# Performance work log

Measured on AMD Instinct MI355X. Metric: run time of the kernel, lower is better.

Reference implementation:

```python
"""Hybrid decoder block: parallel gated token mixers (short gated conv + forgetting attention)
merged by per-channel sigmoid gates, followed by a gated ConvFFN channel mixer. Every
sub-layer is pre-RMSNorm'd and adaLN-modulated (shift, scale, gate) by a per-sequence
conditioning vector c.

Inputs:  x (BATCH, SEQ, D_MODEL) float32, c (BATCH, D_MODEL) float32, per-layer weights
         stacked on a leading DEPTH axis.
Output:  (BATCH, SEQ, D_MODEL) float32.
"""
import jax, jax.numpy as jnp
from jax import lax
import numpy as np

D_MODEL = 1024
BATCH = 2
SEQ = 8192
DEPTH = 1

N_HEADS = 8
HEAD_DIM = 64
ATTN_WIDTH = N_HEADS * HEAD_DIM
CONV_WIDTH = D_MODEL // 2
CONV_K = 3
FFN_CONV_K = 3
D_FF = 2816
Q_BLOCK = 128
N_MOD = 6
RMS_EPS = 1e-6
NEG_INF = -1e30
IN_SPLITS = [CONV_WIDTH, CONV_WIDTH, CONV_WIDTH,
             ATTN_WIDTH, ATTN_WIDTH, ATTN_WIDTH,
             N_HEADS,
             D_MODEL, D_MODEL]
IN_WIDTH = sum(IN_SPLITS)
IN_OFFSETS = list(np.cumsum(IN_SPLITS)[:-1])


def rmsnorm(x, g):
    xf = x.astype(jnp.float32)
    inv = lax.rsqrt(jnp.mean(xf * xf, axis=-1, keepdims=True) + RMS_EPS)
    return (xf * inv).astype(x.dtype) * g


def causal_dwconv(u, w):
    """Causal depthwise conv over positions. u: (B,S,C), w: (K,C); w[K-1] hits position t."""
    K = w.shape[0]
    S = u.shape[1]
    up = jnp.pad(u, ((0, 0), (K - 1, 0), (0, 0)))
    out = up[:, 0:S, :] * w[0]
    for k in range(1, K):
        out = out + up[:, k:k + S, :] * w[k]
    return out


def forgetting_attention(q, k, v, log_f):
    """FoX attention. q,k,v: (B,S,H,hd); log_f: (B,S,H) float32 log forget gates.
    logit[t,s] = q_t.k_s/sqrt(hd) + F[t] - F[s], F = cumsum(log f); causal s <= t.
    Swept over 128-query blocks."""
    B, S, H, hd = q.shape
    nb = S // Q_BLOCK
    scale = 1.0 / np.sqrt(hd)
    F = jnp.cumsum(log_f, axis=1)
    qb = q.reshape(B, nb, Q_BLOCK, H, hd).transpose(1, 0, 3, 2, 4)
    Fq = F.reshape(B, nb, Q_BLOCK, H).transpose(1, 0, 3, 2)
    kh = k.transpose(0, 2, 1, 3)
    vh = v.transpose(0, 2, 1, 3)
    Fk = F.transpose(0, 2, 1)
    kpos = jnp.arange(S)

    def one_block(args):
        i, qi, Fqi = args
        qpos = i * Q_BLOCK + jnp.arange(Q_BLOCK)
        s = jnp.einsum('bhqd,bhkd->bhqk', qi, kh).astype(jnp.float32) * scale
        s = s + (Fqi[..., None] - Fk[:, :, None, :])
        s = jnp.where(kpos[None, :] <= qpos[:, None], s, NEG_INF)
        p = jax.nn.softmax(s, axis=-1)
        return jnp.einsum('bhqk,bhkd->bhqd', p.astype(vh.dtype), vh)

    o = lax.map(one_block, (jnp.arange(nb), qb, Fq))
    return o.transpose(1, 0, 3, 2, 4).reshape(B, S, H * hd)


def setup_inputs(seed: int = 0) -> dict:
    key = jax.random.key(seed)
    ks = jax.random.split(key, 17)
    L = DEPTH

    def nrm(k, shape, s):
        return jax.random.normal(k, shape, jnp.float32) * s

    return {
        "x": nrm(ks[0], (BATCH, SEQ, D_MODEL), 1.0),
        "c": nrm(ks[1], (BATCH, D_MODEL), 1.0),
        "w_ada": nrm(ks[2], (L, D_MODEL, N_MOD * D_MODEL), 0.5 * D_MODEL ** -0.5),
        "b_ada": nrm(ks[3], (L, N_MOD * D_MODEL), 0.02),
        "norm1_g": 1.0 + nrm(ks[4], (L, D_MODEL), 0.02),
        "w_in": nrm(ks[5], (L, D_MODEL, IN_WIDTH), D_MODEL ** -0.5),
        "b_f": 3.0 + nrm(ks[6], (L, N_HEADS), 0.5),
        "conv_a_w": nrm(ks[7], (L, CONV_K, CONV_WIDTH), CONV_K ** -0.5),
        "q_norm_g": 1.0 + nrm(ks[8], (L, HEAD_DIM), 0.02),
        "k_norm_g": 1.0 + nrm(ks[9], (L, HEAD_DIM), 0.02),
        "w_branch_a": nrm(ks[10], (L, CONV_WIDTH, D_MODEL), CONV_WIDTH ** -0.5),
        "w_branch_b": nrm(ks[11], (L, ATTN_WIDTH, D_MODEL), ATTN_WIDTH ** -0.5),
        "w_out": nrm(ks[12], (L, D_MODEL, D_MODEL), D_MODEL ** -0.5),
        "norm2_g": 1.0 + nrm(ks[13], (L, D_MODEL), 0.02),
        "w_up": nrm(ks[14], (L, D_MODEL, 2 * D_FF), D_MODEL ** -0.5),
        "conv_ffn_w": nrm(ks[15], (L, FFN_CONV_K, 2 * D_FF), FFN_CONV_K ** -0.5),
        "w_down": nrm(ks[16], (L, D_FF, D_MODEL), D_FF ** -0.5),
    }


def reference(x, c, w_ada, b_ada, norm1_g, w_in, b_f, conv_a_w, q_norm_g, k_norm_g,
              w_branch_a, w_branch_b, w_out, norm2_g, w_up, conv_ffn_w, w_down):
    B, S, _ = x.shape
    for l in range(DEPTH):
        mod = jnp.einsum('bd,de->be', jax.nn.silu(c), w_ada[l]) + b_ada[l]
        sh1, sc1, g1, sh2, sc2, g2 = jnp.split(mod, N_MOD, axis=-1)

        h = rmsnorm(x, norm1_g[l]) * (1.0 + sc1[:, None, :]) + sh1[:, None, :]
        proj = jnp.einsum('bsd,de->bse', h, w_in[l])
        cb, cc, cv, q, k, v, f_logit, ga, gb = jnp.split(proj, IN_OFFSETS, axis=-1)

        ya = cb * causal_dwconv(cc * cv, conv_a_w[l])

        q = rmsnorm(q.reshape(B, S, N_HEADS, HEAD_DIM), q_norm_g[l])
        k = rmsnorm(k.reshape(B, S, N_HEADS, HEAD_DIM), k_norm_g[l])
        v = v.reshape(B, S, N_HEADS, HEAD_DIM)
        log_f = jax.nn.log_sigmoid((f_logit + b_f[l]).astype(jnp.float32))
        yb = forgetting_attention(q, k, v, log_f)

        ya = jnp.einsum('bsc,cd->bsd', ya, w_branch_a[l])
        yb = jnp.einsum('bsc,cd->bsd', yb, w_branch_b[l])
        merged = jax.nn.sigmoid(ga) * ya + jax.nn.sigmoid(gb) * yb
        mix = jnp.einsum('bsd,de->bse', merged, w_out[l])
        x = x + g1[:, None, :] * mix

        h2 = rmsnorm(x, norm2_g[l]) * (1.0 + sc2[:, None, :]) + sh2[:, None, :]
        u = jnp.einsum('bsd,df->bsf', h2, w_up[l])
        u = causal_dwconv(u, conv_ffn_w[l])
        gate, val = jnp.split(u, 2, axis=-1)
        ff = jnp.einsum('bsf,fd->bsd', jax.nn.silu(gate) * val, w_down[l])
        x = x + g2[:, None, :] * ff
    return x
```

## Files before the change

### kernel.hip

```cpp
#include <hip/hip_runtime.h>
#include <cstdio>
#include <cstdint>
#include <hip/hip_cooperative_groups.h>
namespace pg8 {
#define PG8_LAS __attribute__((address_space(3)))
typedef unsigned short bf16_t;
typedef short bf16x8 __attribute__((ext_vector_type(8)));
typedef float f32x4 __attribute__((ext_vector_type(4)));
typedef unsigned u32x4 __attribute__((ext_vector_type(4)));
constexpr int BM = 256, BK = 64, HALF = 128, HTB = HALF * BK * 2  , STAGE_BYTES = 8 * HTB, NXCD = 8, WGM = 8;

__host__ __device__ __forceinline__ int lds_byte(int r, int c) { const int st = (r >> 4) * 2 + (c >> 5), rr = r & 15, cc = c & 31, ob = rr * 64 + cc * 2; return st * 1024 + (ob ^ (((ob >> 9) & 1) << 5)); }
__host__ __device__ __forceinline__ void stage_rc(int b, int& R, int& C) { const int st = b / 1024, sb = b % 1024, swz = sb ^ (((sb >> 9) & 1) << 5); R = (st >> 1) * 16 + swz / 64; C = (st & 1) * 32 + (swz % 64) / 2; }
__host__ __device__ __forceinline__ int perm32(int rho) { const int n = rho >> 4, i = rho & 15; return 8 * (i >> 2) + 4 * n + (i & 3); }

template <class E, class = void> struct epi_wants_sched { static constexpr bool value = false; };
template <class E> struct epi_wants_sched<E, decltype((void)E::SCHED)> { static constexpr bool value = true; };
struct Unit { int pm, pn; };
struct Gemm { const bf16_t* A; const bf16_t* Bt; int M, N, K; };

struct StaticOrder {
    int nM, nN, nwg, G, c;
    __host__ __device__ void init(int M, int N, int G_, int c_) { nM = M / BM; nN = N / BM; nwg = nM * nN; G = G_; c = c_; }
    __host__ __device__ bool next(int i, Unit& u) const {
        const long L = (long)i * G + c; if (L >= nwg) return false;
        int wgid = (int)L; { const int q = nwg / NXCD, r = nwg % NXCD, xcd = wgid % NXCD, off = wgid / NXCD; wgid = (xcd < r ? xcd * (q + 1) : r * (q + 1) + (xcd - r) * q) + off; }
        const int nig = WGM * nN, gid = wgid / nig, fm = gid * WGM, gsz = (nM - fm) < WGM ? (nM - fm) : WGM;
        u.pm = fm + ((wgid % nig) % gsz); u.pn = (wgid % nig) / gsz; return true;
    }
    __device__ __forceinline__ void a_ready(const Unit&) const {}
    __device__ __forceinline__ void done(const Unit&) const {}
    __host__ __device__ __forceinline__ int arow(const Unit& u) const { return u.pm * BM; }
};
struct HaloOrder : StaticOrder {
    static constexpr int SEQR = 8192, NT_ = 33;
    __host__ __device__ void init(int nseq, int N, int G_, int c_) { nM = nseq * NT_; nN = N / BM; nwg = nM * nN; G = G_; c = c_; }
    __host__ __device__ __forceinline__ int arow(const Unit& u) const { const int b = u.pm / NT_, j = u.pm % NT_; const int st = 254 * j; return b * SEQR + (st < SEQR - 256 ? st : SEQR - 256); }
    __host__ __device__ __forceinline__ int rlo(const Unit& u) const { const int j = u.pm % NT_; return j == 0 ? 0 : (j < NT_ - 1 ? 2 : (254 * (NT_ - 2) + 256) - (SEQR - 256)); }
};

__device__ __forceinline__ unsigned cvt_pk_bf16(float lo, float hi) { unsigned r; asm volatile("v_cvt_pk_bf16_f32 %0, %1, %2" : "=v"(r) : "v"(lo), "v"(hi)); return r; }
typedef float f32x2 __attribute__((ext_vector_type(2)));
__device__ __forceinline__ f32x2 gelu_pk(f32x2 v) {
    const f32x2 av = __builtin_elementwise_abs(v), d = av * 0.2316418882f + 1.0f;
    f32x2 t; t.x = __builtin_amdgcn_rcpf(d.x); t.y = __builtin_amdgcn_rcpf(d.y);
    f32x2 q = t * 0.5307027145f + (-0.7265760135f); q = q * t + 0.7107068705f; q = q * t + (-0.142248368f); q = q * t + 0.127414796f; q = q * t;
    const f32x2 s = (v * v) * (-0.72134752044f);
    f32x2 e; e.x = __builtin_amdgcn_exp2f(s.x); e.y = __builtin_amdgcn_exp2f(s.y);
    const f32x2 m = v * (q * e), r = v - m;
    f32x2 o; o.x = v.x < 0.f ? m.x : r.x; o.y = v.y < 0.f ? m.y : r.y; return o;
}

template <int ACT  > struct EpiBf16 {
    static constexpr bool PERM = true, AFTER_DRAIN = false, MID = false; static_assert(ACT == 0 || ACT == 1, "EpiBf16: ACT is 0 (none) or 1 (gelu_pk)");
    bf16_t* O; int ldc; const float* bias; int split_cols; size_t split_stride; float scale0;
    __device__ __forceinline__ void operator()(const f32x4 (&acc)[2][2][4][2], const Unit& u, int wr, int wc, int fr, int fq) const {
        const int row0 = u.pm * BM + wr * 64 + fr; int colt = u.pn * BM; bf16_t* base = O;
        float sc = 1.f; if (split_cols) { const int t = colt / split_cols; base += (size_t)t * split_stride; colt -= t * split_cols; if (t == 0) sc = scale0; }
        const int col0 = colt + wc * 32 + 8 * fq, bcol0 = u.pn * BM + wc * 32 + 8 * fq;
        f32x4 bv[2][2];
#pragma unroll
        for (int bj = 0; bj < 2; ++bj)
#pragma unroll
            for (int n = 0; n < 2; ++n) bv[bj][n] = bias ? *(const f32x4*)(bias + bcol0 + bj * HALF + 4 * n) : (f32x4){0.f, 0.f, 0.f, 0.f};
#pragma unroll
        for (int ai = 0; ai < 2; ++ai)
#pragma unroll
            for (int m = 0; m < 4; ++m) { bf16_t* rowp = base + (size_t)(row0 + ai * HALF + m * 16) * ldc + col0;
#pragma unroll
                for (int bj = 0; bj < 2; ++bj) { f32x4 v0 = acc[ai][bj][m][0] + bv[bj][0], v1 = acc[ai][bj][m][1] + bv[bj][1];
                    if (ACT == 1) { f32x2 a = gelu_pk((f32x2){v0[0], v0[1]}), b = gelu_pk((f32x2){v0[2], v0[3]}), c = gelu_pk((f32x2){v1[0], v1[1]}), d = gelu_pk((f32x2){v1[2], v1[3]});
                        v0 = (f32x4){a.x, a.y, b.x, b.y}; v1 = (f32x4){c.x, c.y, d.x, d.y}; }
                    v0 = v0 * sc; v1 = v1 * sc; u32x4 w; w.x = cvt_pk_bf16(v0[0], v0[1]); w.y = cvt_pk_bf16(v0[2], v0[3]); w.z = cvt_pk_bf16(v1[0], v1[1]); w.w = cvt_pk_bf16(v1[2], v1[3]);
                    *(u32x4*)(rowp + bj * HALF) = w; } }
    }
};
__device__ __forceinline__ float bf_lo(unsigned w) { return __uint_as_float(w << 16); }
__device__ __forceinline__ float bf_hi(unsigned w) { return __uint_as_float(w & 0xffff0000u); }
__device__ __forceinline__ float sigmoidf_(float x) { return __builtin_amdgcn_rcpf(1.0f + __expf(-x)); }
struct EpiIn {
    static constexpr bool PERM = true, AFTER_DRAIN = false, MID = false;
    bf16_t* CB; size_t st16, offGA, st32; const float* qg; long kdelta; float c2, eps;
    __device__ __forceinline__ void operator()(const f32x4 (&acc)[2][2][4][2], const Unit& u, int wr, int wc, int fr, int fq) const {
        const int pn = u.pn, row0 = u.pm * BM + wr * 64 + fr;
        if (pn >= 6 && pn < 10) {
            const bool isq = pn < 8; bf16_t* base = CB + (size_t)(pn >> 1) * st16; const float* g = qg + (isq ? 0L : kdelta); const float sc = isq ? c2 : 1.f;
            const int hcol = ((pn & 1) * 4 + wc) * 64;
            f32x4 gv[2][2];
#pragma unroll
            for (int bj = 0; bj < 2; ++bj)
#pragma unroll
                for (int n = 0; n < 2; ++n) gv[bj][n] = *(const f32x4*)(g + 32 * bj + 8 * fq + 4 * n);
#pragma unroll
            for (int ai = 0; ai < 2; ++ai)
#pragma unroll
                for (int m = 0; m < 4; ++m) {
                    float ss = 0.f;
#pragma unroll
                    for (int bj = 0; bj < 2; ++bj)
#pragma unroll
                        for (int n = 0; n < 2; ++n) { const f32x4 x = acc[ai][bj][m][n]; ss += (x[0] * x[0] + x[1] * x[1]) + (x[2] * x[2] + x[3] * x[3]); }
                    ss += __shfl_xor(ss, 16); ss += __shfl_xor(ss, 32);
                    const float inv = __builtin_amdgcn_rsqf(ss * (1.0f / 64.0f) + eps) * sc;
                    bf16_t* rowp = base + (size_t)(row0 + ai * HALF + m * 16) * 512 + hcol + 8 * fq;
#pragma unroll
                    for (int bj = 0; bj < 2; ++bj) { const f32x4 v0 = acc[ai][bj][m][0] * inv * gv[bj][0], v1 = acc[ai][bj][m][1] * inv * gv[bj][1];
                        u32x4 w; w.x = cvt_pk_bf16(v0[0], v0[1]); w.y = cvt_pk_bf16(v0[2], v0[3]); w.z = cvt_pk_bf16(v1[0], v1[1]); w.w = cvt_pk_bf16(v1[2], v1[3]);
                        *(u32x4*)(rowp + 32 * bj) = w; }
                }
        } else {
            if (pn >= 12) {
                bf16_t* rb = CB + offGA; bf16_t* sb = rb + st32; const int colg = (pn - 12) * HALF + wc * 32 + 8 * fq;
#pragma unroll
                for (int ai = 0; ai < 2; ++ai)
#pragma unroll
                    for (int m = 0; m < 4; ++m) { const size_t off = (size_t)(row0 + ai * HALF + m * 16) * 1024 + colg; f32x4 rr[2], sg[2];
#pragma unroll
                        for (int n = 0; n < 2; ++n)
#pragma unroll
                            for (int i = 0; i < 4; ++i) { const float ea = __expf(-acc[ai][0][m][n][i]), eb = __expf(-acc[ai][1][m][n][i]); const float sgb = __builtin_amdgcn_rcpf(1.0f + eb);
                                sg[n][i] = sgb; rr[n][i] = (1.0f + eb) * __builtin_amdgcn_rcpf(1.0f + ea); }
                        u32x4 w; w.x = cvt_pk_bf16(rr[0][0], rr[0][1]); w.y = cvt_pk_bf16(rr[0][2], rr[0][3]); w.z = cvt_pk_bf16(rr[1][0], rr[1][1]); w.w = cvt_pk_bf16(rr[1][2], rr[1][3]);
                        *(u32x4*)(rb + off) = w;
                        w.x = cvt_pk_bf16(sg[0][0], sg[0][1]); w.y = cvt_pk_bf16(sg[0][2], sg[0][3]); w.z = cvt_pk_bf16(sg[1][0], sg[1][1]); w.w = cvt_pk_bf16(sg[1][2], sg[1][3]);
                        *(u32x4*)(sb + off) = w; }
                return;
            }
            bf16_t* base; int ldc, colt; const bool sig = false;
            { base = CB + (size_t)(pn >> 1) * st16; ldc = 512; colt = (pn & 1) * 256; }
            const int col0 = colt + wc * 32 + 8 * fq;
#pragma unroll
            for (int ai = 0; ai < 2; ++ai)
#pragma unroll
                for (int m = 0; m < 4; ++m) { bf16_t* rowp = base + (size_t)(row0 + ai * HALF + m * 16) * ldc + col0;
#pragma unroll
                    for (int bj = 0; bj < 2; ++bj) { f32x4 v0 = acc[ai][bj][m][0], v1 = acc[ai][bj][m][1];
                        if (sig) { v0 = (f32x4){sigmoidf_(v0[0]), sigmoidf_(v0[1]), sigmoidf_(v0[2]), sigmoidf_(v0[3])}; v1 = (f32x4){sigmoidf_(v1[0]), sigmoidf_(v1[1]), sigmoidf_(v1[2]), sigmoidf_(v1[3])}; }
                        u32x4 w; w.x = cvt_pk_bf16(v0[0], v0[1]); w.y = cvt_pk_bf16(v0[2], v0[3]); w.z = cvt_pk_bf16(v1[0], v1[1]); w.w = cvt_pk_bf16(v1[2], v1[3]);
                        *(u32x4*)(rowp + bj * HALF) = w; } }
        }
    }
};
struct EpiMerged {
    static constexpr bool PERM = true, AFTER_DRAIN = false, MID = true;
    const bf16_t *GA, *GB; bf16_t* O;
    __device__ __forceinline__ void mid(f32x4 (&acc)[2][2][4][2], const Unit& u, int wr, int wc, int fr, int fq) const {
        int row0 = u.pm * BM + wr * 64 + fr, col0 = u.pn * BM + wc * 32 + 8 * fq;
        asm volatile("" : "+v"(row0), "+v"(col0));
#pragma unroll
        for (int ai = 0; ai < 2; ++ai)
#pragma unroll
            for (int m = 0; m < 4; ++m) { const size_t off = (size_t)(row0 + ai * HALF + m * 16) * 1024 + col0;
#pragma unroll
                for (int bj = 0; bj < 2; ++bj) { const u32x4 a = __builtin_nontemporal_load((const u32x4*)(GA + off + bj * HALF));
                    acc[ai][bj][m][0] *= (f32x4){bf_lo(a.x), bf_hi(a.x), bf_lo(a.y), bf_hi(a.y)}; acc[ai][bj][m][1] *= (f32x4){bf_lo(a.z), bf_hi(a.z), bf_lo(a.w), bf_hi(a.w)}; asm volatile("" ::: "memory"); } }
    }
    __device__ __forceinline__ void operator()(const f32x4 (&acc)[2][2][4][2], const Unit& u, int wr, int wc, int fr, int fq) const {
        const int row0 = u.pm * BM + wr * 64 + fr, col0 = u.pn * BM + wc * 32 + 8 * fq;
#pragma unroll
        for (int ai = 0; ai < 2; ++ai)
#pragma unroll
            for (int m = 0; m < 4; ++m) { const size_t off = (size_t)(row0 + ai * HALF + m * 16) * 1024 + col0;
#pragma unroll
                for (int bj = 0; bj < 2; ++bj) { const u32x4 b = *(const u32x4*)(GB + off + bj * HALF);
                    const f32x4 v0 = acc[ai][bj][m][0] * (f32x4){bf_lo(b.x), bf_hi(b.x), bf_lo(b.y), bf_hi(b.y)}, v1 = acc[ai][bj][m][1] * (f32x4){bf_lo(b.z), bf_hi(b.z), bf_lo(b.w), bf_hi(b.w)};
                    u32x4 w; w.x = cvt_pk_bf16(v0[0], v0[1]); w.y = cvt_pk_bf16(v0[2], v0[3]); w.z = cvt_pk_bf16(v1[0], v1[1]); w.w = cvt_pk_bf16(v1[2], v1[3]);
                    *(u32x4*)(O + off + bj * HALF) = w; asm volatile("" ::: "memory"); } }
    }
};
template <bool NORM> struct EpiRes {
    static constexpr bool PERM = true, AFTER_DRAIN = false, MID = false;
    const float* base; float* out; const float* gacc; const float* gbias; int rows_per_batch, gstride;
    bf16_t* xn; const float* ng; const float* scacc; const float* scbias; float* ssq; bf16_t* x1b;
    __device__ __forceinline__ void operator()(const f32x4 (&acc)[2][2][4][2], const Unit& u, int wr, int wc, int fr, int fq) const {
        const int b = (u.pm * BM) / rows_per_batch, row0 = u.pm * BM + wr * 64 + fr, col0 = u.pn * BM + wc * 32 + 8 * fq;
        f32x4 gv[2][2], av[2][2];
#pragma unroll
        for (int bj = 0; bj < 2; ++bj)
#pragma unroll
            for (int n = 0; n < 2; ++n) { const int c = col0 + bj * HALF + n * 4;
                gv[bj][n] = *(const f32x4*)(gacc + (size_t)b * gstride + c) + *(const f32x4*)(gbias + c);
                if (NORM) av[bj][n] = *(const f32x4*)(ng + c) * (*(const f32x4*)(scacc + (size_t)b * gstride + c) + *(const f32x4*)(scbias + c) + 1.0f); }
#pragma unroll
        for (int ai = 0; ai < 2; ++ai)
#pragma unroll
            for (int m = 0; m < 4; ++m) { const int row = row0 + ai * HALF + m * 16; const size_t off = (size_t)row * 1024 + col0; float ss = 0.f;
#pragma unroll
                for (int bj = 0; bj < 2; ++bj) { f32x4 o[2];
                    if constexpr (NORM) {
#pragma unroll
                        for (int n = 0; n < 2; ++n) { const f32x4 bs = __builtin_nontemporal_load((const f32x4*)(base + off + bj * HALF + n * 4)); o[n] = bs + gv[bj][n] * acc[ai][bj][m][n]; }
                        u32x4 xw; xw.x = cvt_pk_bf16(o[0][0], o[0][1]); xw.y = cvt_pk_bf16(o[0][2], o[0][3]); xw.z = cvt_pk_bf16(o[1][0], o[1][1]); xw.w = cvt_pk_bf16(o[1][2], o[1][3]);
                        *(u32x4*)(x1b + off + bj * HALF) = xw;
                    } else {
                        const u32x4 xb = __builtin_nontemporal_load((const u32x4*)(x1b + off + bj * HALF));
                        o[0] = (f32x4){bf_lo(xb.x), bf_hi(xb.x), bf_lo(xb.y), bf_hi(xb.y)} + gv[bj][0] * acc[ai][bj][m][0]; o[1] = (f32x4){bf_lo(xb.z), bf_hi(xb.z), bf_lo(xb.w), bf_hi(xb.w)} + gv[bj][1] * acc[ai][bj][m][1];
#pragma unroll
                        for (int n = 0; n < 2; ++n) __builtin_nontemporal_store(o[n], (f32x4*)(out + off + bj * HALF + n * 4));
                    }
                    if (NORM) { ss += (o[0][0] * o[0][0] + o[0][1] * o[0][1]) + (o[0][2] * o[0][2] + o[0][3] * o[0][3]) + (o[1][0] * o[1][0] + o[1][1] * o[1][1]) + (o[1][2] * o[1][2] + o[1][3] * o[1][3]);
                        const f32x4 h0 = o[0] * av[bj][0], h1 = o[1] * av[bj][1];
                        u32x4 w; w.x = cvt_pk_bf16(h0[0], h0[1]); w.y = cvt_pk_bf16(h0[2], h0[3]); w.z = cvt_pk_bf16(h1[0], h1[1]); w.w = cvt_pk_bf16(h1[2], h1[3]);
                        *(u32x4*)(xn + off + bj * HALF) = w; } }
                if (NORM) { ss += __shfl_xor(ss, 16); ss += __shfl_xor(ss, 32); if (fq == 0) atomicAdd(ssq + row, ss); }
                if (m & 1) asm volatile("" ::: "memory"); }
    }
};
__device__ __forceinline__ float dpp_ror1(float x) { return __builtin_bit_cast(float, __builtin_amdgcn_update_dpp(0, __builtin_bit_cast(int, x), 0x121, 0xf, 0xf, false)); }
__device__ __forceinline__ float dpp_ror2(float x) { return __builtin_bit_cast(float, __builtin_amdgcn_update_dpp(0, __builtin_bit_cast(int, x), 0x122, 0xf, 0xf, false)); }
struct EpiUpConv {
    static constexpr bool PERM = true, AFTER_DRAIN = false, MID = false, SCHED = true;
    bf16_t* ACT; const float* ssq; const float* cvec; const float* cw; PG8_LAS float* ex; float invk, eps; int dff, nup, rows_per_batch;
    template <class Sched> __device__ __forceinline__ void run(f32x4 (&acc)[2][2][4][2], const Unit& u, const Sched& S, int wr, int wc, int fr, int fq) const {
        const int arow = S.arow(u), rlo = S.rlo(u), b = arow / rows_per_batch, wid = wr * 4 + wc;
        const int slot0 = u.pn * BM + wc * 32 + 8 * fq, ch0 = u.pn * HALF + wc * 32 + 8 * fq;
        { f32x4 cv[2][2];
#pragma unroll
          for (int bj = 0; bj < 2; ++bj)
#pragma unroll
              for (int n = 0; n < 2; ++n) cv[bj][n] = *(const f32x4*)(cvec + (size_t)b * nup + slot0 + bj * HALF + n * 4);
#pragma unroll
          for (int ai = 0; ai < 2; ++ai)
#pragma unroll
              for (int m = 0; m < 4; ++m) { const float inv = __builtin_amdgcn_rsqf(ssq[arow + ai * HALF + wr * 64 + m * 16 + fr] * invk + eps);
#pragma unroll
                  for (int bj = 0; bj < 2; ++bj)
#pragma unroll
                      for (int n = 0; n < 2; ++n) acc[ai][bj][m][n] = acc[ai][bj][m][n] * inv + cv[bj][n]; } }
        if (fr >= 14) {
#pragma unroll
            for (int ai = 0; ai < 2; ++ai) { PG8_LAS f32x4* d = (PG8_LAS f32x4*)(ex + ((((wid * 2 + ai) * 2 + (fr - 14)) * 4 + fq) * 16));
                d[0] = acc[ai][0][3][0]; d[1] = acc[ai][0][3][1]; d[2] = acc[ai][1][3][0]; d[3] = acc[ai][1][3][1]; }
        }
        asm volatile("s_waitcnt lgkmcnt(0)" ::: "memory"); __builtin_amdgcn_s_barrier(); asm volatile("" ::: "memory");
        typedef unsigned u32x2 __attribute__((ext_vector_type(2)));
#pragma unroll
        for (int n = 0; n < 2; ++n) {
            f32x4 w[3][2];
#pragma unroll
            for (int k = 0; k < 3; ++k)
#pragma unroll
                for (int bj = 0; bj < 2; ++bj) w[k][bj] = *(const f32x4*)(cw + (size_t)k * nup + bj * dff + ch0 + n * 4);
#pragma unroll
            for (int ai = 0; ai < 2; ++ai) {
                f32x4 p1[2], p2[2];
                if (wr == 1 || ai == 1) { const int sw = wr == 1 ? wid - 4 : wid + 4, sa = wr == 1 ? ai : 0;
                    const PG8_LAS f32x4* e1 = (const PG8_LAS f32x4*)(ex + ((((sw * 2 + sa) * 2 + 1) * 4 + fq) * 16)); const PG8_LAS f32x4* e2 = (const PG8_LAS f32x4*)(ex + ((((sw * 2 + sa) * 2 + 0) * 4 + fq) * 16));
#pragma unroll
                    for (int bj = 0; bj < 2; ++bj) { const f32x4 r1 = e1[bj * 2 + n], r2 = e2[bj * 2 + n]; p1[bj] = r1; p2[bj] = fr == 0 ? r2 : r1; }
                } else {
#pragma unroll
                    for (int bj = 0; bj < 2; ++bj) { p1[bj] = (f32x4){0.f, 0.f, 0.f, 0.f}; p2[bj] = (f32x4){0.f, 0.f, 0.f, 0.f}; }
                }
#pragma unroll
                for (int m = 0; m < 4; ++m) {
                    f32x4 cvv[2];
#pragma unroll
                    for (int bj = 0; bj < 2; ++bj) { const f32x4 x = acc[ai][bj][m][n]; f32x4 t1, t2, q1, q2;
#pragma unroll
                        for (int i = 0; i < 4; ++i) { t1[i] = dpp_ror1(x[i]); t2[i] = dpp_ror2(x[i]); q1[i] = fr >= 1 ? t1[i] : p1[bj][i]; q2[i] = fr >= 2 ? t2[i] : p2[bj][i]; }
                        cvv[bj] = w[0][bj] * q2 + w[1][bj] * q1 + w[2][bj] * x;
                        p1[bj] = t1; p2[bj] = t2; }
                    const int lr = ai * HALF + wr * 64 + m * 16 + fr;
                    f32x4 o;
#pragma unroll
                    for (int i = 0; i < 4; ++i) { const float g0 = cvv[0][i]; o[i] = g0 * __builtin_amdgcn_rcpf(1.0f + __expf(-g0)) * cvv[1][i]; }
                    if (lr >= rlo) { u32x2 wv; wv.x = cvt_pk_bf16(o[0], o[1]); wv.y = cvt_pk_bf16(o[2], o[3]); *(u32x2*)(ACT + (size_t)(arow + lr) * dff + ch0 + n * 4) = wv; }
                }
            }
        }
    }
};
struct EpiUp {
    static constexpr bool PERM = true, AFTER_DRAIN = false, MID = false;
    bf16_t* O; int ldc; const float* ssq; const float* cvec; float invk, eps;
    __device__ __forceinline__ void operator()(const f32x4 (&acc)[2][2][4][2], const Unit& u, int wr, int wc, int fr, int fq) const {
        const int row0 = u.pm * BM + wr * 64 + fr, col0 = u.pn * BM + wc * 32 + 8 * fq;
        f32x4 cv[2][2];
#pragma unroll
        for (int bj = 0; bj < 2; ++bj)
#pragma unroll
            for (int n = 0; n < 2; ++n) cv[bj][n] = *(const f32x4*)(cvec + col0 + bj * HALF + n * 4);
#pragma unroll
        for (int ai = 0; ai < 2; ++ai)
#pragma unroll
            for (int m = 0; m < 4; ++m) { const int row = row0 + ai * HALF + m * 16; const float inv = __builtin_amdgcn_rsqf(ssq[row] * invk + eps);
                bf16_t* rowp = O + (size_t)row * ldc + col0;
#pragma unroll
                for (int bj = 0; bj < 2; ++bj) { const f32x4 v0 = acc[ai][bj][m][0] * inv + cv[bj][0], v1 = acc[ai][bj][m][1] * inv + cv[bj][1];
                    u32x4 w; w.x = cvt_pk_bf16(v0[0], v0[1]); w.y = cvt_pk_bf16(v0[2], v0[3]); w.z = cvt_pk_bf16(v1[0], v1[1]); w.w = cvt_pk_bf16(v1[2], v1[3]);
                    *(u32x4*)(rowp + bj * HALF) = w; } }
    }
};
template <class Epi, class Sched, bool ALIGN_EPI = false, bool SP2 = false>
__device__ __forceinline__ void gemm_phase(PG8_LAS unsigned char* lds, const Gemm g, const Sched& S, const Epi& E) {
    const int tid = threadIdx.x, wid = __builtin_amdgcn_readfirstlane(tid >> 6), lane = tid & 63, wr = wid >> 2, wc = wid & 3, fr = lane & 15, fq = lane >> 4;
    const int K = g.K, nt = K / BK;
    unsigned voffA[2], voffB[2];
#pragma unroll
    for (int i = 0; i < 2; ++i) { int R, C; stage_rc(tid * 16 + i * 8192, R, C); const int Rb = Epi::PERM ? ((R & ~31) + perm32(R & 31)) : R;
        voffA[i] = (unsigned)(R * K + C) * 2u; voffB[i] = (unsigned)(Rb * K + C) * 2u; }
    const size_t kstep = (size_t)(BK * 2);
    const size_t hstep = (size_t)HALF * K * 2;
    const size_t tstep = 2 * hstep;
    const unsigned ldsw = (unsigned)wid * 1024u;
    const int aoff = lds_byte(wr * 64 + fr, fq * 8), boff = lds_byte(wc * 32 + fr, fq * 8);
#define PG8_SA(b, h) (((b) * 2 + (h)) * HTB)
#define PG8_SB(b, h) ((4 + (b) * 2 + (h)) * HTB)
// ... 426 lines not shown
    __syncthreads();
    if (threadIdx.x == 0) {
        unsigned* bar = b.bar;
        __builtin_amdgcn_s_waitcnt(0);
        unsigned nloc = b.st[0], nx = b.st[1];
        if (nloc == 0u) { xcd_barrier_complete(bar, b.x, nloc, nx); b.st[0] = nloc; b.st[1] = nx; }
        const unsigned old = xb_add(&bar[XB_XSUB(b.x)], 1u);
        const unsigned gen = old / nloc;
        if (old + 1u == (gen + 1u) * nloc) {
            __builtin_amdgcn_fence(__ATOMIC_RELEASE, "agent");
            asm volatile("s_waitcnt vmcnt(0)" ::: "memory");
            const unsigned og = xb_add(&bar[XB_TOP], 1u);
            const unsigned tg = og / nx;
            if (og + 1u == (tg + 1u) * nx) xb_add(&bar[XB_TOPGEN], 1u);
            else XB_SPIN(xb_ld(&bar[XB_TOPGEN]) == tg, bar);
            __builtin_amdgcn_fence(__ATOMIC_ACQUIRE, "agent");
            xb_add(&bar[XB_XGEN(b.x)], 1u);
            asm volatile("s_waitcnt vmcnt(0)" ::: "memory");
        } else {
            XB_SPIN(xb_ld(&bar[XB_XGEN(b.x)]) == gen, bar);
            __builtin_amdgcn_fence(__ATOMIC_ACQUIRE, "agent");
            asm volatile("s_waitcnt vmcnt(0)" ::: "memory");
        }
    }
    __syncthreads();
}
__device__ __forceinline__ void grid_bar(unsigned* ctr, unsigned target) {
    asm volatile("s_waitcnt vmcnt(0) lgkmcnt(0)" ::: "memory");
    __syncthreads();
    if (threadIdx.x == 0) {
        __builtin_amdgcn_fence(__ATOMIC_RELEASE, "agent");
        asm volatile("s_waitcnt vmcnt(0)" ::: "memory");
        __hip_atomic_fetch_add(ctr, 1u, __ATOMIC_RELAXED, __HIP_MEMORY_SCOPE_AGENT);
        while (__hip_atomic_load(ctr, __ATOMIC_RELAXED, __HIP_MEMORY_SCOPE_AGENT) < target) __builtin_amdgcn_s_sleep(2);
        __builtin_amdgcn_fence(__ATOMIC_ACQUIRE, "agent");
        asm volatile("s_waitcnt vmcnt(0)" ::: "memory");
    }
    __syncthreads();
}
struct Args { const float* in[17]; float* out; unsigned char* ws; int ph_lo, ph_hi; };
enum { I_X = 0, I_C, I_WADA, I_BADA, I_N1G, I_WIN, I_BF, I_CONVA, I_QG, I_KG, I_WBA, I_WBB, I_WOUT, I_N2G, I_WUP, I_CONVF, I_WDN };

__device__ __forceinline__ void transpose_item(const float* W, int ldw, int k0, int c0, bfu* WT, int K, int dk0, int drow0, LAS float* scr, int lane) {
    { const int kr = lane >> 3, nc = (lane & 7) * 4; f32x4 v[8];
#pragma unroll
      for (int i = 0; i < 8; ++i) v[i] = __builtin_nontemporal_load((const f32x4*)(W + (size_t)(k0 + 8 * i + kr) * ldw + c0 + nc));
#pragma unroll
      for (int i = 0; i < 8; ++i) { LAS float* d = scr + (8 * i + kr) * 33 + nc; d[0] = v[i].x; d[1] = v[i].y; d[2] = v[i].z; d[3] = v[i].w; } }
    LDS_WAIT(); asm volatile("" ::: "memory");
    const int c = lane & 7;
#pragma unroll
    for (int j = 0; j < 4; ++j) { const int n = (lane >> 3) + 8 * j; const LAS float* s = scr + (8 * c) * 33 + n;
        v4u o; o.x = pk2(s[0 * 33], s[1 * 33]); o.y = pk2(s[2 * 33], s[3 * 33]); o.z = pk2(s[4 * 33], s[5 * 33]); o.w = pk2(s[6 * 33], s[7 * 33]);
        *(v4u*)(WT + (size_t)(drow0 + n) * K + dk0 + 8 * c) = o; }
    LDS_WAIT(); asm volatile("" ::: "memory");
}

template <int NK = 64> __device__ __forceinline__ void gemv2_item(const float* W, int ldw, int n0, int k0, float c0, float c1, float* out0, float* out1, int lane) {
    f32x4 s0 = {0.f, 0.f, 0.f, 0.f}, s1 = {0.f, 0.f, 0.f, 0.f};
    const float* wp = W + (size_t)k0 * ldw + n0 + 4 * lane;
#pragma unroll 16
    for (int kk = 0; kk < NK; ++kk) { const f32x4 w = __builtin_nontemporal_load((const f32x4*)(wp + (size_t)kk * ldw)); s0 += w * __shfl(c0, kk); s1 += w * __shfl(c1, kk); }
    float* o0 = out0 + n0 + 4 * lane; float* o1 = out1 + n0 + 4 * lane;
    atomicAdd(o0, s0.x); atomicAdd(o0 + 1, s0.y); atomicAdd(o0 + 2, s0.z); atomicAdd(o0 + 3, s0.w);
    atomicAdd(o1, s1.x); atomicAdd(o1 + 1, s1.y); atomicAdd(o1 + 2, s1.z); atomicAdd(o1 + 3, s1.w);
}
template <bool FLOG>
__device__ __forceinline__ void norm_rows(const float* X, const float* gain, const float* modacc, const float* bada, int sh_slot, int sc_slot, bfu* XN, const LAS float* wf, const float* bf_, float* LF, int gw, int NGW, int lane) {
    for (int m0 = gw * 8; m0 < M; m0 += NGW * 8) {
        const int b = m0 / T;
        f32x4 A[4], Bv[4];
#pragma unroll
        for (int j = 0; j < 4; ++j) { const int col = 256 * j + 4 * lane;
            const f32x4 g = *(const f32x4*)(gain + col);
            const f32x4 sc = *(const f32x4*)(modacc + b * NMOD + sc_slot * D + col) + *(const f32x4*)(bada + sc_slot * D + col);
            const f32x4 sh = *(const f32x4*)(modacc + b * NMOD + sh_slot * D + col) + *(const f32x4*)(bada + sh_slot * D + col);
            A[j] = g * (sc + 1.0f); Bv[j] = sh; }
        f32x4 vv[2][4][4];
#pragma unroll
        for (int g = 0; g < 2; ++g)
#pragma unroll
            for (int q = 0; q < 4; ++q) { const f32x4* xr = (const f32x4*)(X + (size_t)(m0 + 4 * g + q) * D) + lane;
#pragma unroll
                for (int j = 0; j < 4; ++j) vv[g][q][j] = __builtin_nontemporal_load(xr + 64 * j); }
#pragma unroll
        for (int g = 0; g < 2; ++g) { const int r0 = 4 * g;
            f32x4 (&v)[4][4] = vv[g]; float s2[4];
#pragma unroll
            for (int q = 0; q < 4; ++q) { s2[q] = 0.f;
#pragma unroll
                for (int j = 0; j < 4; ++j) s2[q] += (v[q][j].x * v[q][j].x + v[q][j].y * v[q][j].y) + (v[q][j].z * v[q][j].z + v[q][j].w * v[q][j].w); }
#pragma unroll
            for (int o = 1; o < 64; o <<= 1) {
#pragma unroll
                for (int q = 0; q < 4; ++q) s2[q] += __shfl_xor(s2[q], o); }
#pragma unroll
            for (int q = 0; q < 4; ++q) { const int m = m0 + r0 + q;
                const float inv = __builtin_amdgcn_rsqf(s2[q] * (1.0f / D) + RMS_EPS);
                unsigned long long* o8 = (unsigned long long*)(XN + (size_t)m * D) + lane;
#pragma unroll
                for (int j = 0; j < 4; ++j) { v[q][j] = v[q][j] * inv * A[j] + Bv[j];
                    o8[64 * j] = (unsigned long long)pk2(v[q][j].x, v[q][j].y) | ((unsigned long long)pk2(v[q][j].z, v[q][j].w) << 32); }
                if (FLOG) {
                    asm volatile("" ::: "memory");
                    float p[8];
#pragma unroll
                    for (int h = 0; h < 8; ++h) { p[h] = 0.f;
#pragma unroll
                        for (int j = 0; j < 4; ++j) { const f32x4 w = *(const LAS f32x4*)(wf + h * D + 256 * j + 4 * lane); p[h] += (v[q][j].x * w.x + v[q][j].y * w.y) + (v[q][j].z * w.z + v[q][j].w * w.w); } }
#pragma unroll
                    for (int h = 0; h < 4; ++h) { const float send = (lane & 1) ? p[h] : p[h + 4], keep = (lane & 1) ? p[h + 4] : p[h]; p[h] = keep + __shfl_xor(send, 1); }
#pragma unroll
                    for (int h = 0; h < 2; ++h) { const float send = (lane & 2) ? p[h] : p[h + 2], keep = (lane & 2) ? p[h + 2] : p[h]; p[h] = keep + __shfl_xor(send, 2); }
                    { const float send = (lane & 4) ? p[0] : p[1], keep = (lane & 4) ? p[1] : p[0]; p[0] = keep + __shfl_xor(send, 4); }
                    p[0] += __shfl_xor(p[0], 8); p[0] += __shfl_xor(p[0], 16); p[0] += __shfl_xor(p[0], 32);
                    if (lane < 8) { const int h = ((lane & 1) << 2) | (lane & 2) | ((lane & 4) >> 2); const float z = p[0] + bf_[h]; LF[(size_t)((m / T) * 8 + h) * T + (m % T)] = fminf(z, 0.f) - log1pf(__expf(-fabsf(z))); }
                }
            }
        }
    }
}

__global__ void __launch_bounds__(NWAVES * 64, 2) fwd_kernel(Args args) {
    extern __shared__ __attribute__((aligned(16))) unsigned char lds[];
    LAS unsigned char* ldsp = (LAS unsigned char*)lds;
    const int wave = __builtin_amdgcn_readfirstlane((int)threadIdx.x >> 6);
    const int G = gridDim.x; const int bx = blockIdx.x; const int vcu = (G % 8 == 0) ? (bx % 8) * (G / 8) + bx / 8 : bx;
    const int gw = vcu * NWAVES + wave, NGW = G * NWAVES;
#define PH_IDS int tid = threadIdx.x; asm volatile("" : "+v"(tid)); const int lane = tid & 63; (void)lane
    unsigned char* ws = args.ws;
    float* modacc = (float*)(ws + WS_MODACC);
    float* ssq = (float*)(ws + WS_SSQ); float* cvec = (float*)(ws + WS_CVEC);
    float* LF = (float*)(ws + WS_LF); float* GF = (float*)(ws + WS_G);
    bfu *Win_t = (bfu*)(ws + WS_WIN), *Wab_t = (bfu*)(ws + WS_WAB), *Wout_t = (bfu*)(ws + WS_WOUT), *Wup_t = (bfu*)(ws + WS_WUP), *Wdn_t = (bfu*)(ws + WS_WDN);
    bfu *XN = (bfu*)(ws + WS_XN), *YAB = (bfu*)(ws + WS_YAB), *CB = (bfu*)(ws + WS_CB), *CC = (bfu*)(ws + WS_CC), *CV = (bfu*)(ws + WS_CV);
    bfu *QB = (bfu*)(ws + WS_Q), *KB = (bfu*)(ws + WS_K), *VB = (bfu*)(ws + WS_V), *GA = (bfu*)(ws + WS_GA), *GB = (bfu*)(ws + WS_GB);
    bfu* X1B = (bfu*)(ws + 100 * MiB);
    bfu *MERGED = (bfu*)(ws + WS_MERGED), *UH = (bfu*)(ws + WS_UH), *ACT = (bfu*)(ws + WS_ACT);
    const float* x = args.in[I_X]; float* out = args.out; const float* bada = args.in[I_BADA];
    const int lo = args.ph_lo, hi = args.ph_hi;
#ifndef PHMASK
#define PHMASK 0xfff
#endif
#define IN(k) (((PHMASK >> (k)) & 1) && lo <= (k) && (k) < hi)
    { volatile LAS unsigned* misc = (volatile LAS unsigned*)(ldsp + 146432); if (threadIdx.x < 2) misc[threadIdx.x] = 0u; __syncthreads(); }
    if (args.ph_lo < 0) cg::this_grid().sync();
    const XcdBarrier xbar = xcd_barrier_post((unsigned*)(ws + WS_CTL + 65536), (volatile LAS unsigned*)(ldsp + 146432));
    unsigned* barctr = (unsigned*)(ws + WS_CTL + 256);
#define SEAM(k) do { if (IN(k) && (IN((k) + 1) || ((k) == 5 && IN(7)) || ((k) == 7 && IN(11)))) { xcd_barrier(xbar); } } while (0)

    if (IN(0)) {
        PH_IDS;
        for (int i = (vcu * NWAVES * 64) + tid; i < M; i += G * NWAVES * 64) ssq[i] = 0.f;
        for (int r = gw; r < 24 * 64; r += NGW) {
            const int nb = r % 24, kc = r / 24, k0 = kc * 16; const float* c = args.in[I_C];
            gemv2_item<16>(args.in[I_WADA], NMOD, nb * 256, k0, siluf_(c[k0 + (lane & 15)]), siluf_(c[D + k0 + (lane & 15)]), modacc, modacc + NMOD, lane);
        }
    }
    SEAM(0);
    if (IN(1)) {
        PH_IDS;
        LAS float* wf = (LAS float*)ldsp;
        for (int k = tid; k < D; k += NWAVES * 64) { const float* src = args.in[I_WIN] + (size_t)k * INW + 3072; const f32x4 a = *(const f32x4*)src, b = *(const f32x4*)(src + 4);
            wf[0 * D + k] = a.x; wf[1 * D + k] = a.y; wf[2 * D + k] = a.z; wf[3 * D + k] = a.w; wf[4 * D + k] = b.x; wf[5 * D + k] = b.y; wf[6 * D + k] = b.z; wf[7 * D + k] = b.w; }
        __syncthreads();
        norm_rows<true>(x, args.in[I_N1G], modacc, bada, 0, 1, XN, wf, args.in[I_BF], LF, gw, NGW, lane);
        {
            LAS float* scr = (LAS float*)(ldsp + 32768 + wave * 8448);
            constexpr int I_IN = 16 * 160, I_AB = 16 * 32, I_OUT = 16 * 32, I_UP = 16 * 176, I_DN = 44 * 32;
            constexpr int NITEMS = I_IN + I_AB + I_OUT + I_UP + I_DN;
            for (int it = gw; it < NITEMS; it += NGW) {
                int r = it;
                if (r < I_IN) { const int kb = r / 160, db = r % 160, d0 = 32 * db, pn = d0 >> 8, s = d0 & 255;
                    int srcs = s; if (pn >= 6 && pn < 10) { const int bj = s >> 7, wc = (s >> 5) & 3; srcs = 64 * wc + 32 * bj; }
                    int col = 256 * pn + srcs; if (pn >= 12) col = 3072 + (s >> 7) * 1024 + 128 * (pn - 12) + (s & 127);
                    if (col >= 3072) col += 8;
                    transpose_item(args.in[I_WIN], INW, 64 * kb, col, Win_t, D, 64 * kb, d0, scr, lane); continue; }
                r -= I_IN;
                if (r < I_AB) { const int kb = r / 32, nb = r % 32;
                    transpose_item(kb < 8 ? args.in[I_WBA] : args.in[I_WBB], D, 64 * (kb & 7), 32 * nb, Wab_t, D, 64 * kb, 32 * nb, scr, lane); continue; }
                r -= I_AB;
                if (r < I_OUT) { const int kb = r / 32, nb = r % 32; transpose_item(args.in[I_WOUT], D, 64 * kb, 32 * nb, Wout_t, D, 64 * kb, 32 * nb, scr, lane); continue; }
                r -= I_OUT;
                if (r < I_UP) { const int kb = r / 176, nb = r % 176, d0 = 32 * nb; const int col = ((d0 & 255) >> 7) * DFF + 128 * (d0 >> 8) + (d0 & 127);
                    transpose_item(args.in[I_WUP], NUP, 64 * kb, col, Wup_t, D, 64 * kb, d0, scr, lane); continue; }
                r -= I_UP;
                { const int kb = r / 32, nb = r % 32; transpose_item(args.in[I_WDN], D, 64 * kb, 32 * nb, Wdn_t, DFF, 64 * kb, 32 * nb, scr, lane); }
            }
        }
        __syncthreads();
    }
    SEAM(1);
    if (IN(2)) {
        PH_IDS;
        if (bx < 16) {
            LAS float* tot = (LAS float*)(ldsp + 140 * 1024);
            const int t0 = wave * 1024 + lane * 16;
            float v[16];
            { const f32x4* lf4 = (const f32x4*)(LF + (size_t)bx * T + t0);
#pragma unroll
              for (int j = 0; j < 4; ++j) { const f32x4 q = lf4[j]; v[4 * j] = q.x; v[4 * j + 1] = q.y; v[4 * j + 2] = q.z; v[4 * j + 3] = q.w; } }
#pragma unroll
            for (int j = 1; j < 16; ++j) v[j] += v[j - 1];
            float incl = v[15];
#pragma unroll
            for (int o = 1; o < 64; o <<= 1) { const float y = __shfl_up(incl, o); if (lane >= o) incl += y; }
            const float excl = incl - v[15];
            if (lane == 63) tot[wave] = incl;
            __syncthreads();
            float off = 0.f;
            for (int w = 0; w < wave; ++w) off += tot[w];
#pragma unroll
            for (int j = 0; j < 16; ++j) GF[(size_t)bx * T + t0 + j] = -(off + excl + v[j]) * LOG2E;
            LAS float* Gl = (LAS float*)ldsp;
#pragma unroll
            for (int j = 0; j < 16; ++j) Gl[t0 + j] = -(off + excl + v[j]) * LOG2E;
            float cthr;
            { const float gq = fabsf(args.in[I_QG][lane]), gk = fabsf(args.in[I_KG][lane]); float mq = gq, mk = gk;
#pragma unroll
              for (int o = 1; o < 64; o <<= 1) { mq = fmaxf(mq, __shfl_xor(mq, o)); mk = fmaxf(mk, __shfl_xor(mk, o)); }
              cthr = 2.0f * (8.0f * mq * mk * 1.02f * LOG2E) + 32.0f; }
            __syncthreads();
            if (tid < 32) { const int qb = tid, NT = 4 * (qb + 1); const float gq0 = Gl[256 * qb]; int lo_ = 0, hi_ = NT / 2 - 2;
                while (lo_ < hi_) { const int mid = (lo_ + hi_ + 1) >> 1; if (gq0 - Gl[128 * mid - 1] > cthr) lo_ = mid; else hi_ = mid - 1; }
                ((int*)(ws + WS_UINFO))[bx * 32 + qb] = 2 * lo_; }
            __syncthreads();
        }
        pg8::Gemm g{XN, Win_t, M, NIN, D}; pg8::StaticOrder S; S.init(M, NIN, G, bx);
        pg8::EpiIn E{CB, (size_t)(16 * MiB / 2), (size_t)((WS_GA - WS_CB) / 2), (size_t)(32 * MiB / 2), args.in[I_QG], (long)(args.in[I_KG] - args.in[I_QG]), 0.125f * LOG2E, RMS_EPS};
        pg8::gemm_phase<pg8::EpiIn, pg8::StaticOrder, true, true>(ldsp, g, S, E);
    }
    SEAM(2);
    if (IN(3)) {
        PH_IDS;
        LAS float* fk = (LAS float*)(ldsp + 86016);
        LAS int* ucost = (LAS int*)(ldsp + 122880); LAS int* uord = ucost + 512; LAS int* slot = uord + 512;
        { const int u = tid; ucost[u] = 4 * ((u & 31) + 1) - ((const int*)(ws + WS_UINFO))[u]; }
        __syncthreads();
        { const int my = ucost[tid]; int rank = 0;
          for (int j = 0; j < 512; ++j) { const int c = ucost[j]; rank += (c > my || (c == my && j < tid)) ? 1 : 0; }
          uord[rank] = tid; }
        __syncthreads();
        for (;;) {
            if (threadIdx.x == 0) slot[0] = (int)__hip_atomic_fetch_add((unsigned*)(ws + WS_UNITCTR), 1u, __ATOMIC_RELAXED, __HIP_MEMORY_SCOPE_AGENT);
            __syncthreads();
            const int p = __builtin_amdgcn_readfirstlane(slot[0]);
            __syncthreads();
            if (p >= 512) break;
            const int u = __builtin_amdgcn_readfirstlane(uord[p]), bh = u >> 5, qb = u & 31, ts = __builtin_amdgcn_readfirstlane(4 * (qb + 1) - ucost[u]);
            const f32x4* gsrc = (const f32x4*)(GF + (size_t)bh * T);
            int t2 = threadIdx.x; asm volatile("" : "+v"(t2));
            for (int i = t2 + 16 * ts; i < (qb + 1) * 64; i += NWAVES * 64) ((LAS f32x4*)fk)[i] = gsrc[i];
            __syncthreads();
            attn_body::attn_unit<20>(bh >> 3, bh & 7, qb, (const attn_body::bf16*)QB, (const attn_body::bf16*)KB, (const attn_body::bf16*)VB, (attn_body::bf16*)(YAB + CW), (char*)lds, fk + 64 * ts, ts);
        }
        { int t3 = threadIdx.x; asm volatile("" : "+v"(t3)); const int lane = t3 & 63;
          const float* cw = args.in[I_CONVA];
          for (;;) {
            if (t3 == 0) slot[0] = (int)__hip_atomic_fetch_add((unsigned*)(ws + WS_UNITCTR + 128), 1u, __ATOMIC_RELAXED, __HIP_MEMORY_SCOPE_AGENT);
            __syncthreads();
            const int q = __builtin_amdgcn_readfirstlane(slot[0]);
            __syncthreads();
            if (q >= 344) break;
            if (q >= 256) {
                float s0[16], s1[16];
#pragma unroll
                for (int i = 0; i < 16; ++i) { const int k = 16 * lane + i; const float bb = bada[3 * D + k]; s0[i] = modacc[3 * D + k] + bb; s1[i] = modacc[NMOD + 3 * D + k] + bb; }
                for (int r = 0; r < 8; ++r) { const int n = 64 * (q - 256) + 8 * wave + r;
                    const v4u wa = *(const v4u*)(Wup_t + (size_t)n * D + 16 * lane), wb = *(const v4u*)(Wup_t + (size_t)n * D + 16 * lane + 8);
                    float a0 = 0.f, a1 = 0.f;
#pragma unroll
                    for (int i = 0; i < 4; ++i) { const float w0 = blo(wa[i]), w1 = bhi(wa[i]), w2 = blo(wb[i]), w3 = bhi(wb[i]);
                        a0 += w0 * s0[2 * i] + w1 * s0[2 * i + 1] + w2 * s0[8 + 2 * i] + w3 * s0[8 + 2 * i + 1];
                        a1 += w0 * s1[2 * i] + w1 * s1[2 * i + 1] + w2 * s1[8 + 2 * i] + w3 * s1[8 + 2 * i + 1]; }
                    a0 = wave_sum(a0); a1 = wave_sum(a1);
                    if (lane == 0) { cvec[n] = a0; cvec[NUP + n] = a1; } }
                continue;
            }
            const int m0 = 64 * q + 8 * wave;
            {
            const int t0 = m0 % T, col = lane * 8;
            float w0[8], w1[8], w2[8], p2[8], p1[8];
#pragma unroll
            for (int i = 0; i < 8; ++i) { w0[i] = cw[col + i]; w1[i] = cw[CW + col + i]; w2[i] = cw[2 * CW + col + i]; p2[i] = 0.f; p1[i] = 0.f; }
            if (t0 != 0) {
                const v4u a2 = *(const v4u*)(CC + (size_t)(m0 - 2) * CW + col), b2 = *(const v4u*)(CV + (size_t)(m0 - 2) * CW + col);
                const v4u a1 = *(const v4u*)(CC + (size_t)(m0 - 1) * CW + col), b1 = *(const v4u*)(CV + (size_t)(m0 - 1) * CW + col);
#pragma unroll
                for (int i = 0; i < 4; ++i) { p2[2 * i] = blo(a2[i]) * blo(b2[i]); p2[2 * i + 1] = bhi(a2[i]) * bhi(b2[i]); p1[2 * i] = blo(a1[i]) * blo(b1[i]); p1[2 * i + 1] = bhi(a1[i]) * bhi(b1[i]); }
            }
#pragma unroll
            for (int r = 0; r < 8; ++r) { const size_t m = (size_t)(m0 + r);
                const v4u a = *(const v4u*)(CC + m * CW + col), b = *(const v4u*)(CV + m * CW + col), cbv = *(const v4u*)(CB + m * CW + col);
                float cur[8], y[8];
#pragma unroll
                for (int i = 0; i < 4; ++i) { cur[2 * i] = blo(a[i]) * blo(b[i]); cur[2 * i + 1] = bhi(a[i]) * bhi(b[i]); }
#pragma unroll
                for (int i = 0; i < 8; ++i) { const float cbf = (i & 1) ? bhi(cbv[i >> 1]) : blo(cbv[i >> 1]); y[i] = cbf * (w0[i] * p2[i] + w1[i] * p1[i] + w2[i] * cur[i]); p2[i] = p1[i]; p1[i] = cur[i]; }
                v4u o; o.x = pk2(y[0], y[1]); o.y = pk2(y[2], y[3]); o.z = pk2(y[4], y[5]); o.w = pk2(y[6], y[7]);
                *(v4u*)(YAB + m * D + col) = o; }
            }
          }
        }
    }
    SEAM(3);
    if (IN(4)) {
        pg8::Gemm g{YAB, Wab_t, M, D, D}; pg8::StaticOrder S; S.init(M, D, G, bx);
        pg8::EpiMerged E{GA, GB, MERGED};
        pg8::gemm_phase<pg8::EpiMerged, pg8::StaticOrder, true, true>(ldsp, g, S, E);
    }
    SEAM(4);
    if (IN(5)) {
        pg8::Gemm g{MERGED, Wout_t, M, D, D}; pg8::StaticOrder S; S.init(M, D, G, bx);
        pg8::EpiRes<true> E{x, out, modacc + 2 * D, bada + 2 * D, T, NMOD, XN, args.in[I_N2G], modacc + 4 * D, bada + 4 * D, ssq, X1B};
        pg8::gemm_phase<pg8::EpiRes<true>, pg8::StaticOrder, true, true>(ldsp, g, S, E);
    }
    SEAM(5);
    if (IN(7)) {
        pg8::Gemm g{XN, Wup_t, M, NUP, D}; pg8::HaloOrder S; S.init(BATCH, NUP, G, bx);
        pg8::EpiUpConv E{ACT, ssq, cvec, args.in[I_CONVF], (LAS float*)(ldsp + 131072), 1.0f / D, RMS_EPS, DFF, NUP, T};
        pg8::gemm_phase<pg8::EpiUpConv, pg8::HaloOrder, true, true>(ldsp, g, S, E);
    }
    SEAM(7);
    if (IN(11)) {
        pg8::Gemm g{ACT, Wdn_t, M, D, DFF}; pg8::StaticOrder S; S.init(M, D, G, bx);
        pg8::EpiRes<false> E{nullptr, out, modacc + 5 * D, bada + 5 * D, T, NMOD, nullptr, nullptr, nullptr, nullptr, nullptr, X1B};
        pg8::gemm_phase<pg8::EpiRes<false>, pg8::StaticOrder, true, true>(ldsp, g, S, E);
    }
#undef IN
// ... 31 lines not shown
```

Before: 707.0 us.

## Store raw gate sigmoids separately and restructure adaLN modulation GEMV with LDS reduction

The in-projection epilogue for the gate columns stops interleaving ga/gb into one tile that produced a ratio and a sigmoid. It now writes plain sigmoid(ga) and sigmoid(gb) as ordinary tiles, and the merged-branch mid-epilogue computes the ratio sigmoid(ga)/sigmoid(gb) on the fly from two loads. The weight transpose drops the special column interleave to match. Separately, the modulation GEMV in phase 0 is reorganized so each workgroup handles a 128-k chunk across waves, reduces in LDS, and issues one atomic per column, cutting global atomic traffic. The trade is an extra load plus reciprocal in the merge epilogue.

```diff
diff --git a/kernel.hip b/kernel.hip
--- a/kernel.hip
+++ b/kernel.hip
@@ -109,25 +109,9 @@
                         *(u32x4*)(rowp + 32 * bj) = w; }
                 }
         } else {
-            if (pn >= 12) {
-                bf16_t* rb = CB + offGA; bf16_t* sb = rb + st32; const int colg = (pn - 12) * HALF + wc * 32 + 8 * fq;
-#pragma unroll
-                for (int ai = 0; ai < 2; ++ai)
-#pragma unroll
-                    for (int m = 0; m < 4; ++m) { const size_t off = (size_t)(row0 + ai * HALF + m * 16) * 1024 + colg; f32x4 rr[2], sg[2];
-#pragma unroll
-                        for (int n = 0; n < 2; ++n)
-#pragma unroll
-                            for (int i = 0; i < 4; ++i) { const float ea = __expf(-acc[ai][0][m][n][i]), eb = __expf(-acc[ai][1][m][n][i]); const float sgb = __builtin_amdgcn_rcpf(1.0f + eb);
-                                sg[n][i] = sgb; rr[n][i] = (1.0f + eb) * __builtin_amdgcn_rcpf(1.0f + ea); }
-                        u32x4 w; w.x = cvt_pk_bf16(rr[0][0], rr[0][1]); w.y = cvt_pk_bf16(rr[0][2], rr[0][3]); w.z = cvt_pk_bf16(rr[1][0], rr[1][1]); w.w = cvt_pk_bf16(rr[1][2], rr[1][3]);
-                        *(u32x4*)(rb + off) = w;
-                        w.x = cvt_pk_bf16(sg[0][0], sg[0][1]); w.y = cvt_pk_bf16(sg[0][2], sg[0][3]); w.z = cvt_pk_bf16(sg[1][0], sg[1][1]); w.w = cvt_pk_bf16(sg[1][2], sg[1][3]);
-                        *(u32x4*)(sb + off) = w; }
-                return;
-            }
-            bf16_t* base; int ldc, colt; const bool sig = false;
-            { base = CB + (size_t)(pn >> 1) * st16; ldc = 512; colt = (pn & 1) * 256; }
+            bf16_t* base; int ldc, colt; bool sig = false;
+            if (pn < 12) { base = CB + (size_t)(pn >> 1) * st16; ldc = 512; colt = (pn & 1) * 256; }
+            else { base = CB + offGA + (size_t)((pn - 12) >> 2) * st32; ldc = 1024; colt = ((pn - 12) & 3) * 256; sig = true; }
             const int col0 = colt + wc * 32 + 8 * fq;
 #pragma unroll
             for (int ai = 0; ai < 2; ++ai)
@@ -152,8 +136,13 @@
 #pragma unroll
             for (int m = 0; m < 4; ++m) { const size_t off = (size_t)(row0 + ai * HALF + m * 16) * 1024 + col0;
 #pragma unroll
-                for (int bj = 0; bj < 2; ++bj) { const u32x4 a = __builtin_nontemporal_load((const u32x4*)(GA + off + bj * HALF));
-                    acc[ai][bj][m][0] *= (f32x4){bf_lo(a.x), bf_hi(a.x), bf_lo(a.y), bf_hi(a.y)}; acc[ai][bj][m][1] *= (f32x4){bf_lo(a.z), bf_hi(a.z), bf_lo(a.w), bf_hi(a.w)}; asm volatile("" ::: "memory"); } }
+                for (int bj = 0; bj < 2; ++bj) { const u32x4 a = *(const u32x4*)(GA + off + bj * HALF), b = *(const u32x4*)(GB + off + bj * HALF);
+                    f32x4 r0, r1;
+                    r0[0] = bf_lo(a.x) * __builtin_amdgcn_rcpf(bf_lo(b.x)); r0[1] = bf_hi(a.x) * __builtin_amdgcn_rcpf(bf_hi(b.x));
+                    r0[2] = bf_lo(a.y) * __builtin_amdgcn_rcpf(bf_lo(b.y)); r0[3] = bf_hi(a.y) * __builtin_amdgcn_rcpf(bf_hi(b.y));
+                    r1[0] = bf_lo(a.z) * __builtin_amdgcn_rcpf(bf_lo(b.z)); r1[1] = bf_hi(a.z) * __builtin_amdgcn_rcpf(bf_hi(b.z));
+                    r1[2] = bf_lo(a.w) * __builtin_amdgcn_rcpf(bf_lo(b.w)); r1[3] = bf_hi(a.w) * __builtin_amdgcn_rcpf(bf_hi(b.w));
+                    acc[ai][bj][m][0] *= r0; acc[ai][bj][m][1] *= r1; asm volatile("" ::: "memory"); } }
     }
     __device__ __forceinline__ void operator()(const f32x4 (&acc)[2][2][4][2], const Unit& u, int wr, int wc, int fr, int fq) const {
         const int row0 = u.pm * BM + wr * 64 + fr, col0 = u.pn * BM + wc * 32 + 8 * fq;
@@ -886,10 +875,22 @@
     if (IN(0)) {
         PH_IDS;
         for (int i = (vcu * NWAVES * 64) + tid; i < M; i += G * NWAVES * 64) ssq[i] = 0.f;
-        for (int r = gw; r < 24 * 64; r += NGW) {
-            const int nb = r % 24, kc = r / 24, k0 = kc * 16; const float* c = args.in[I_C];
-            gemv2_item<16>(args.in[I_WADA], NMOD, nb * 256, k0, siluf_(c[k0 + (lane & 15)]), siluf_(c[D + k0 + (lane & 15)]), modacc, modacc + NMOD, lane);
-        }
+        { LAS float* red = (LAS float*)ldsp;
+          for (int it = vcu; it < 24 * 8; it += G) {
+            const int nb = it % 24, kc = it / 24, k0 = kc * 128 + wave * 16; const float* c = args.in[I_C];
+            const float c0 = siluf_(c[k0 + (lane & 15)]), c1 = siluf_(c[D + k0 + (lane & 15)]);
+            f32x4 s0 = {0.f, 0.f, 0.f, 0.f}, s1 = {0.f, 0.f, 0.f, 0.f};
+            const float* wp = args.in[I_WADA] + (size_t)k0 * NMOD + nb * 256 + 4 * lane;
+#pragma unroll
+            for (int kk = 0; kk < 16; ++kk) { const f32x4 w = __builtin_nontemporal_load((const f32x4*)(wp + (size_t)kk * NMOD)); s0 += w * __shfl(c0, kk); s1 += w * __shfl(c1, kk); }
+            *(LAS f32x4*)(red + (wave * 2 + 0) * 256 + 4 * lane) = s0; *(LAS f32x4*)(red + (wave * 2 + 1) * 256 + 4 * lane) = s1;
+            __syncthreads();
+            { const int bsel = tid >> 8, col = tid & 255; float a = 0.f;
+#pragma unroll
+              for (int w = 0; w < 8; ++w) a += red[(w * 2 + bsel) * 256 + col];
+              atomicAdd(modacc + bsel * NMOD + nb * 256 + col, a); }
+            __syncthreads();
+          } }
     }
     SEAM(0);
     if (IN(1)) {
@@ -907,8 +908,7 @@
                 int r = it;
                 if (r < I_IN) { const int kb = r / 160, db = r % 160, d0 = 32 * db, pn = d0 >> 8, s = d0 & 255;
                     int srcs = s; if (pn >= 6 && pn < 10) { const int bj = s >> 7, wc = (s >> 5) & 3; srcs = 64 * wc + 32 * bj; }
-                    int col = 256 * pn + srcs; if (pn >= 12) col = 3072 + (s >> 7) * 1024 + 128 * (pn - 12) + (s & 127);
-                    if (col >= 3072) col += 8;
+                    int col = 256 * pn + srcs; if (col >= 3072) col += 8;
                     transpose_item(args.in[I_WIN], INW, 64 * kb, col, Win_t, D, 64 * kb, d0, scr, lane); continue; }
                 r -= I_IN;
                 if (r < I_AB) { const int kb = r / 32, nb = r % 32;
```

New measurement: 686.5 us. 1.03x faster.
